# Optimization experiments

Measured on AMD Instinct MI355X. Metric: run time of the kernel, lower is better.

The kernel has to match this reference:

```python
import jax, jax.numpy as jnp
from jax import lax

D_MODEL = 2048
BATCH = 4
SEQ = 2048
DEPTH = 1
DEC_BATCH = 128
DEC_SEQ = 1

BR_W = D_MODEL // 2
N_BRANCH = 3
GMLP_GROUPS = 4
CHUNK = 128
LRU_BLOCKS = 8
LRU_BLOCK = BR_W // LRU_BLOCKS
CONV_W = 4
LRU_C = 8.0
N_MEM = 256
XA_HEADS = 4
XA_HEAD_DIM = BR_W // XA_HEADS
D_FF = 5632
IN_COLS = 5 * BR_W + N_BRANCH * D_MODEL
LN_EPS = 1e-5
ALPHA = (2.0 * DEPTH) ** 0.25
BETA = (8.0 * DEPTH) ** -0.25


def layer_norm(x, g, b):
    xf = x.astype(jnp.float32)
    mu = jnp.mean(xf, axis=-1, keepdims=True)
    var = jnp.mean(jnp.square(xf - mu), axis=-1, keepdims=True)
    return ((xf - mu) * lax.rsqrt(var + LN_EPS) * g.astype(jnp.float32) + b.astype(jnp.float32)).astype(x.dtype)


def swiglu_ffn(x, w_gu, w_down):
    g, u = jnp.split(x @ w_gu, 2, axis=-1)
    return (jax.nn.silu(g) * u) @ w_down


def chunk_spatial_gate(u, v, w_s, b_s):
    bsz, t, c = v.shape
    cl = min(t, CHUNK)
    pad = (-t) % cl
    vp = jnp.pad(v, ((0, 0), (0, pad), (0, 0)))
    nc = (t + pad) // cl
    vc = vp.reshape(bsz, nc, cl, GMLP_GROUPS, c // GMLP_GROUPS)
    mask = jnp.tril(jnp.ones((cl, cl), dtype=bool))
    w = jnp.where(mask, w_s[:, :cl, :cl], jnp.zeros((), w_s.dtype))
    s = jnp.einsum('gts,bnsgc->bntgc', w, vc) + b_s[:, :cl].T[None, None, :, :, None]
    s = s.reshape(bsz, nc * cl, c)[:, :t]
    return u * s


def causal_conv(x, buf, w, b):
    t = x.shape[1]
    xp = jnp.concatenate([buf.astype(x.dtype), x], axis=1)
    out = b
    for k in range(CONV_W):
        out = out + xp[:, k:k + t] * w[k]
    return out, xp[:, -(CONV_W - 1):]


def rg_lru(x, h0, w_a, b_a, w_x, b_x, lam):
    bsz, t, c = x.shape
    xb = x.reshape(bsz, t, LRU_BLOCKS, LRU_BLOCK)
    r = jax.nn.sigmoid((jnp.einsum('btki,kij->btkj', xb, w_a).reshape(bsz, t, c) + b_a).astype(jnp.float32))
    i = jax.nn.sigmoid((jnp.einsum('btki,kij->btkj', xb, w_x).reshape(bsz, t, c) + b_x).astype(jnp.float32))
    log_a = -LRU_C * r * jax.nn.softplus(-lam.astype(jnp.float32))
    a = jnp.exp(log_a)
    bterm = jnp.sqrt(-jnp.expm1(2.0 * log_a)) * (i * x.astype(jnp.float32))
    bterm = bterm.at[:, 0].add(a[:, 0] * h0.astype(jnp.float32))

    def combine(p, q):
        a1, b1 = p
        a2, b2 = q
        return a1 * a2, a2 * b1 + b2

    _, h = lax.associative_scan(combine, (a, bterm), axis=1)
    return h.astype(x.dtype), h[:, -1].astype(x.dtype)


def cross_attention(q, k, v):
    s = jnp.einsum('bthd,bmhd->bhtm', q, k).astype(jnp.float32) * (XA_HEAD_DIM ** -0.5)
    p = jax.nn.softmax(s, axis=-1).astype(v.dtype)
    return jnp.einsum('bhtm,bmhd->bthd', p, v)


def memory_kv(mem, g, b, w_kv):
    bsz = mem.shape[0]
    k, v = jnp.split(layer_norm(mem, g, b) @ w_kv, 2, axis=-1)
    return (k.reshape(bsz, N_MEM, XA_HEADS, XA_HEAD_DIM), v.reshape(bsz, N_MEM, XA_HEADS, XA_HEAD_DIM))


def token_mixer(x, mem_k, mem_v, conv_buf, h0, p):
    bsz, t, _ = x.shape
    z = x @ p['w_in']
    u, v, rx, rg, q, gl = jnp.split(z, [BR_W, 2 * BR_W, 3 * BR_W, 4 * BR_W, 5 * BR_W], axis=-1)
    u = jax.nn.gelu(u)
    v = layer_norm(jax.nn.gelu(v), p['gmlp_ln_g'], p['gmlp_ln_b'])
    y_gmlp = chunk_spatial_gate(u, v, p['gmlp_w_s'], p['gmlp_b_s'])
    xc, new_buf = causal_conv(rx, conv_buf, p['conv_w'], p['conv_b'])
    h, h_last = rg_lru(xc, h0, p['lru_w_a'], p['lru_b_a'], p['lru_w_x'], p['lru_b_x'], p['lru_lambda'])
    y_lru = jax.nn.gelu(rg) * h
    y_xa = cross_attention(q.reshape(bsz, t, XA_HEADS, XA_HEAD_DIM), mem_k, mem_v).reshape(bsz, t, BR_W)
    ys = jnp.stack([y_gmlp, y_lru, y_xa], axis=2)
    proj = jnp.einsum('btkc,kcd->btkd', ys, p['w_branch'])
    gates = jax.nn.sigmoid(gl.reshape(bsz, t, N_BRANCH, D_MODEL) + p['gate_b'])
    merged = jnp.einsum('btkd,btkd->btd', gates, proj)
    return merged @ p['w_out'], v, new_buf, h_last


def decoder_layer(x, mem_k, mem_v, conv_buf, h0, p):
    x = layer_norm(ALPHA * x + 0.5 * swiglu_ffn(x, p['ffn1_w_gu'], p['ffn1_w_down']), p['ln1_g'], p['ln1_b'])
    m, v_rows, new_buf, h_last = token_mixer(x, mem_k, mem_v, conv_buf, h0, p)
    x = layer_norm(ALPHA * x + m, p['ln2_g'], p['ln2_b'])
    x = layer_norm(ALPHA * x + 0.5 * swiglu_ffn(x, p['ffn2_w_gu'], p['ffn2_w_down']), p['ln3_g'], p['ln3_b'])
    return x, v_rows, new_buf, h_last


def _nrm(key, shape, scale):
    return scale * jax.random.normal(key, shape, jnp.float32)


def _gain(key, shape):
    return 1.0 + _nrm(key, shape, 0.02)


def setup_inputs(seed: int = 0) -> dict:
    key = jax.random.key(seed)
    ks = list(jax.random.split(key, 48))
    L, D = DEPTH, D_MODEL
    x_prompt = _nrm(ks[0], (BATCH, SEQ, D), 1.0)
    x_sample = _nrm(ks[1], (DEC_BATCH, DEC_SEQ, D), 1.0)
    mem_prompt = _nrm(ks[2], (BATCH, N_MEM, D), 1.0)
    cache_mem_k = _nrm(ks[3], (L, DEC_BATCH, N_MEM, XA_HEADS, XA_HEAD_DIM), 1.0)
    cache_mem_v = _nrm(ks[4], (L, DEC_BATCH, N_MEM, XA_HEADS, XA_HEAD_DIM), BETA)
    state_conv = _nrm(ks[5], (L, DEC_BATCH, CONV_W - 1, BR_W), 1.0)
    state_lru_h = _nrm(ks[6], (L, DEC_BATCH, BR_W), 0.5)
    ffn1_w_gu = _nrm(ks[7], (L, D, 2 * D_FF), BETA * D ** -0.5)
    ffn1_w_down = _nrm(ks[8], (L, D_FF, D), BETA * D_FF ** -0.5)
    ln1_g = _gain(ks[9], (L, D))
    ln1_b = _nrm(ks[10], (L, D), 0.02)
    w_in = _nrm(ks[11], (L, D, IN_COLS), D ** -0.5)
    gate_b = _nrm(ks[12], (L, N_BRANCH, D), 0.1)
    gmlp_ln_g = _gain(ks[13], (L, BR_W))
    gmlp_ln_b = _nrm(ks[14], (L, BR_W), 0.02)
    gmlp_w_s = _nrm(ks[15], (L, GMLP_GROUPS, CHUNK, CHUNK), CHUNK ** -0.5)
    gmlp_b_s = 1.0 + _nrm(ks[16], (L, GMLP_GROUPS, CHUNK), 0.1)
    conv_w = _nrm(ks[17], (L, CONV_W, BR_W), CONV_W ** -0.5)
    conv_b = _nrm(ks[18], (L, BR_W), 0.02)
    lru_w_a = _nrm(ks[19], (L, LRU_BLOCKS, LRU_BLOCK, LRU_BLOCK), LRU_BLOCK ** -0.5)
    lru_b_a = _nrm(ks[20], (L, BR_W), 0.02)
    lru_w_x = _nrm(ks[21], (L, LRU_BLOCKS, LRU_BLOCK, LRU_BLOCK), LRU_BLOCK ** -0.5)
    lru_b_x = _nrm(ks[22], (L, BR_W), 0.02)
    a_c = jax.random.uniform(ks[23], (L, BR_W), jnp.float32, 0.9, 0.999)
    a_base = a_c ** (1.0 / LRU_C)
    lru_lambda = jnp.log(a_base) - jnp.log1p(-a_base)
    mem_ln_g = _gain(ks[24], (L, D))
    mem_ln_b = _nrm(ks[25], (L, D), 0.02)
    w_mem_kv = jnp.concatenate([_nrm(ks[26], (L, D, BR_W), D ** -0.5),
                                _nrm(ks[27], (L, D, BR_W), BETA * D ** -0.5)], axis=-1)
    w_branch = _nrm(ks[28], (L, N_BRANCH, BR_W, D), BETA * BR_W ** -0.5)
    w_out = _nrm(ks[29], (L, D, D), BETA * D ** -0.5)
    ln2_g = _gain(ks[30], (L, D))
    ln2_b = _nrm(ks[31], (L, D), 0.02)
    ffn2_w_gu = _nrm(ks[32], (L, D, 2 * D_FF), BETA * D ** -0.5)
    ffn2_w_down = _nrm(ks[33], (L, D_FF, D), BETA * D_FF ** -0.5)
    ln3_g = _gain(ks[34], (L, D))
    ln3_b = _nrm(ks[35], (L, D), 0.02)
    return {'x_prompt': x_prompt, 'x_sample': x_sample, 'mem_prompt': mem_prompt,
            'cache_mem_k': cache_mem_k, 'cache_mem_v': cache_mem_v,
            'state_conv': state_conv, 'state_lru_h': state_lru_h,
            'ffn1_w_gu': ffn1_w_gu, 'ffn1_w_down': ffn1_w_down, 'ln1_g': ln1_g, 'ln1_b': ln1_b,
            'w_in': w_in, 'gate_b': gate_b, 'gmlp_ln_g': gmlp_ln_g, 'gmlp_ln_b': gmlp_ln_b,
            'gmlp_w_s': gmlp_w_s, 'gmlp_b_s': gmlp_b_s, 'conv_w': conv_w, 'conv_b': conv_b,
            'lru_w_a': lru_w_a, 'lru_b_a': lru_b_a, 'lru_w_x': lru_w_x, 'lru_b_x': lru_b_x,
            'lru_lambda': lru_lambda, 'mem_ln_g': mem_ln_g, 'mem_ln_b': mem_ln_b, 'w_mem_kv': w_mem_kv,
            'w_branch': w_branch, 'w_out': w_out, 'ln2_g': ln2_g, 'ln2_b': ln2_b,
            'ffn2_w_gu': ffn2_w_gu, 'ffn2_w_down': ffn2_w_down, 'ln3_g': ln3_g, 'ln3_b': ln3_b}


def reference(x_prompt, x_sample, mem_prompt, cache_mem_k, cache_mem_v, state_conv, state_lru_h,
              ffn1_w_gu, ffn1_w_down, ln1_g, ln1_b, w_in, gate_b, gmlp_ln_g, gmlp_ln_b, gmlp_w_s, gmlp_b_s,
              conv_w, conv_b, lru_w_a, lru_b_a, lru_w_x, lru_b_x, lru_lambda, mem_ln_g, mem_ln_b, w_mem_kv,
              w_branch, w_out, ln2_g, ln2_b, ffn2_w_gu, ffn2_w_down, ln3_g, ln3_b):
    xp, xs = x_prompt, x_sample
    bsz_p = x_prompt.shape[0]
    mk_p, mv_p, cb_p, hh_p, cb_s, hh_s, vr_s = [], [], [], [], [], [], []
    for l in range(DEPTH):
        p = {'ffn1_w_gu': ffn1_w_gu[l], 'ffn1_w_down': ffn1_w_down[l], 'ln1_g': ln1_g[l], 'ln1_b': ln1_b[l],
             'w_in': w_in[l], 'gate_b': gate_b[l], 'gmlp_ln_g': gmlp_ln_g[l], 'gmlp_ln_b': gmlp_ln_b[l],
             'gmlp_w_s': gmlp_w_s[l], 'gmlp_b_s': gmlp_b_s[l], 'conv_w': conv_w[l], 'conv_b': conv_b[l],
             'lru_w_a': lru_w_a[l], 'lru_b_a': lru_b_a[l], 'lru_w_x': lru_w_x[l], 'lru_b_x': lru_b_x[l],
             'lru_lambda': lru_lambda[l], 'w_branch': w_branch[l], 'w_out': w_out[l],
             'ln2_g': ln2_g[l], 'ln2_b': ln2_b[l], 'ffn2_w_gu': ffn2_w_gu[l], 'ffn2_w_down': ffn2_w_down[l],
             'ln3_g': ln3_g[l], 'ln3_b': ln3_b[l]}
        k_p, v_p = memory_kv(mem_prompt, mem_ln_g[l], mem_ln_b[l], w_mem_kv[l])
        zbuf = jnp.zeros((bsz_p, CONV_W - 1, BR_W), xp.dtype)
        zh = jnp.zeros((bsz_p, BR_W), xp.dtype)
        xp, _, nb_p, nh_p = decoder_layer(xp, k_p, v_p, zbuf, zh, p)
        xs, vrows_s, nb_s, nh_s = decoder_layer(xs, cache_mem_k[l], cache_mem_v[l], state_conv[l], state_lru_h[l], p)
        mk_p.append(k_p)
        mv_p.append(v_p)
        cb_p.append(nb_p)
        hh_p.append(nh_p)
        cb_s.append(nb_s)
        hh_s.append(nh_s)
        vr_s.append(vrows_s)
    return (xp, xs, jnp.stack(mk_p), jnp.stack(mv_p), jnp.stack(cb_p), jnp.stack(hh_p),
            jnp.stack(cb_s), jnp.stack(hh_s), jnp.stack(vr_s))
```

## Files before the change

### kernel.hip

```cpp
#include <hip/hip_runtime.h>
#include <hip/hip_cooperative_groups.h>
#include <cstdio>
#include <cstdint>
namespace cg = cooperative_groups;

#define LAS __attribute__((address_space(3)))
typedef unsigned short bf16_t;
typedef short bf16x8 __attribute__((ext_vector_type(8)));
typedef short bf16x4 __attribute__((ext_vector_type(4)));
typedef float f32x4 __attribute__((ext_vector_type(4)));
typedef float f32x2 __attribute__((ext_vector_type(2)));
typedef unsigned u32x4 __attribute__((ext_vector_type(4)));
typedef unsigned u32x2 __attribute__((ext_vector_type(2)));

constexpr int D = 2048, FF = 5632, BW = 1024, NZ = 11264;
constexpr int MP = 8192, MS = 128, MR = MP + MS, MPAD = 8448;
constexpr int SEQ = 2048, NB = 4, NMEM = 256, NH = 4, HD = 256;
constexpr float LN_EPS = 1e-5f;
constexpr float ALPHA = 1.189207115002721f;
constexpr int NTHREADS = 512, NWAVES = 8;

constexpr int XCD_BAR_WORDS_ = 3456;
constexpr size_t al256(size_t x) { return (x + 255) & ~(size_t)255; }
constexpr size_t WS_WGU1 = 0;
// ... 454 lines not shown
        } }
    LDS_WAIT(); asm volatile("" ::: "memory");
}
__device__ __forceinline__ void ln_row(const float* yrow, const float* g, const float* b, float* of, bf16_t* ob, int lane) {
    f32x4 v[8]; float s = 0.f;
#pragma unroll
    for (int j = 0; j < 8; ++j) { v[j] = *(const f32x4*)(yrow + 4 * lane + 256 * j); s += (v[j][0] + v[j][1]) + (v[j][2] + v[j][3]); }
    const float mean = wave_sum(s) * (1.f / D); float s2 = 0.f;
#pragma unroll
    for (int j = 0; j < 8; ++j) { v[j] = v[j] - mean; s2 += (v[j][0] * v[j][0] + v[j][1] * v[j][1]) + (v[j][2] * v[j][2] + v[j][3] * v[j][3]); }
    const float rstd = 1.0f / sqrtf(wave_sum(s2) * (1.f / D) + LN_EPS);
#pragma unroll
    for (int j = 0; j < 8; ++j) {
        const f32x4 gg = *(const f32x4*)(g + 4 * lane + 256 * j), bb = *(const f32x4*)(b + 4 * lane + 256 * j);
        const f32x4 o = v[j] * rstd * gg + bb;
        if (of) __builtin_nontemporal_store(o, (f32x4*)(of + 4 * lane + 256 * j));
        if (ob) { u32x2 w; w.x = cvt_pk_bf16(o[0], o[1]); w.y = cvt_pk_bf16(o[2], o[3]); *(u32x2*)(ob + 4 * lane + 256 * j) = w; }
    }
}

#define XB_TMO      128
#define XB_XCNT(j)  (256  + 64 * (j))
#define XB_XSUB(j)  (1280 + 64 * (j))
#define XB_XGEN(j)  (2304 + 64 * (j))
#define XB_TOP      3328
#define XB_TOPGEN   3392
#define XCD_BAR_WORDS 3456
#define XB_SPIN_CAP (1u << 22)
__device__ __forceinline__ unsigned xb_ld(unsigned* p)              { return __hip_atomic_load(p, __ATOMIC_RELAXED, __HIP_MEMORY_SCOPE_AGENT); }
__device__ __forceinline__ unsigned xb_add(unsigned* p, unsigned v) { return __hip_atomic_fetch_add(p, v, __ATOMIC_RELAXED, __HIP_MEMORY_SCOPE_AGENT); }
__device__ __forceinline__ unsigned xb_xcc_id() { return (unsigned)__builtin_amdgcn_s_getreg((3 << 11) | 20) & 0xFu; }
#define XB_SPIN(cond, bar) do { unsigned _sp = 0; while (cond) { __builtin_amdgcn_s_sleep(1); \
    if ((++_sp & 255u) == 0u) { if (xb_ld(&(bar)[XB_TMO])) break; if (_sp > XB_SPIN_CAP) { atomicAdd(&(bar)[XB_TMO], 1u); break; } } } } while (0)
struct XcdBarrier { unsigned* bar; unsigned x; volatile LAS unsigned* st; };
__device__ __forceinline__ XcdBarrier xcd_barrier_post(unsigned* bar, volatile LAS unsigned* st) {
    XcdBarrier b; b.bar = bar; b.x = xb_xcc_id(); b.st = st;
    if (threadIdx.x == 0) (void)xb_add(&bar[XB_XCNT(b.x)], 1u);
    return b;
}
__device__ __forceinline__ void xcd_barrier_complete(unsigned* bar, unsigned x, unsigned& nloc, unsigned& nx) {
    const unsigned G = gridDim.x * gridDim.y * gridDim.z;
    unsigned sum, cnt, mine, sp = 0u;
    for (;;) {
        sum = 0u; cnt = 0u; mine = 0u;
#pragma unroll
        for (unsigned j = 0; j < 16; ++j) { const unsigned c = xb_ld(&bar[XB_XCNT(j)]); sum += c; cnt += (c > 0u) ? 1u : 0u; mine = (j == x) ? c : mine; }
        if (sum == G) break;
        __builtin_amdgcn_s_sleep(1);
        if ((++sp & 255u) == 0u) { if (xb_ld(&bar[XB_TMO])) break; if (sp > XB_SPIN_CAP) { atomicAdd(&bar[XB_TMO], 1u); break; } }
    }
    nloc = mine > 0u ? mine : 1u; nx = cnt > 0u ? cnt : 1u;
}
__device__ __forceinline__ void xcd_barrier(const XcdBarrier& b) {
    asm volatile("s_waitcnt vmcnt(0)" ::: "memory");
    __syncthreads();
    if (threadIdx.x == 0) {
        unsigned* bar = b.bar;
        __builtin_amdgcn_s_waitcnt(0);
        unsigned nloc = b.st[0], nx = b.st[1];
        if (nloc == 0u) { xcd_barrier_complete(bar, b.x, nloc, nx); b.st[0] = nloc; b.st[1] = nx; }
        const unsigned old = xb_add(&bar[XB_XSUB(b.x)], 1u);
        const unsigned gen = old / nloc;
        if (old + 1u == (gen + 1u) * nloc) {
            __builtin_amdgcn_fence(__ATOMIC_RELEASE, "agent");
            asm volatile("s_waitcnt vmcnt(0)" ::: "memory");
            const unsigned og = xb_add(&bar[XB_TOP], 1u);
            const unsigned tg = og / nx;
            if (og + 1u == (tg + 1u) * nx) xb_add(&bar[XB_TOPGEN], 1u);
            else XB_SPIN(xb_ld(&bar[XB_TOPGEN]) == tg, bar);
            __builtin_amdgcn_fence(__ATOMIC_ACQUIRE, "agent");
            xb_add(&bar[XB_XGEN(b.x)], 1u);
            asm volatile("s_waitcnt vmcnt(0)" ::: "memory");
        } else {
            XB_SPIN(xb_ld(&bar[XB_XGEN(b.x)]) == gen, bar);
            __builtin_amdgcn_fence(__ATOMIC_ACQUIRE, "agent");
            asm volatile("s_waitcnt vmcnt(0)" ::: "memory");
        }
    }
    __syncthreads();
}

template <int MODE>
__device__ __forceinline__ void skinny(LAS unsigned char* lds, int bid, int G, int wave, int lane, const bf16_t* A, int lda, const bf16_t* Bt, int ldb, int K,
                                       float* Ys, const float* res, float alpha, float scale, const bf16_t* Zs, bf16_t* MBs,
                                       const float* rin, const float* lg, const float* lb, bf16_t* ybs, float* rout) {
    const int fr = lane & 15, fq = lane >> 4, tw = wave & 3, kh = wave >> 2;
    LAS f32x4* red = (LAS f32x4*)lds;
    for (int T0 = bid * 4; T0 < 1024; T0 += G * 4) {
        const int T = T0 + tw, rt = T >> 7, ct = T & 127;
        f32x4 tot = (f32x4){0.f, 0.f, 0.f, 0.f};
        if (MODE == 0) {
            const int kb = kh * (K / 2);
            const bf16_t* ap = A + (size_t)(rt * 16 + fr) * lda + kb + fq * 8;
            const bf16_t* bp = Bt + (size_t)(ct * 16 + fr) * ldb + kb + fq * 8;
#pragma unroll 16
            for (int ks = 0; ks < K / 64; ++ks) {
                const bf16x8 af = *(const bf16x8*)(ap + ks * 32), bfv = *(const bf16x8*)(bp + ks * 32);
                tot = __builtin_amdgcn_mfma_f32_16x16x32_bf16(bfv, af, tot, 0, 0, 0);
            }
        } else {
#pragma unroll
            for (int k = 0; k < 3; ++k) {
                const int kb = kh * (BW / 2);
                const bf16_t* ap = A + (size_t)(rt * 16 + fr) * lda + k * BW + kb + fq * 8;
                const bf16_t* bp = Bt + (size_t)k * D * BW + (size_t)(ct * 16 + fr) * ldb + kb + fq * 8;
                f32x4 acc = (f32x4){0.f, 0.f, 0.f, 0.f};
#pragma unroll 8
                for (int ks = 0; ks < BW / 64; ++ks) {
                    const bf16x8 af = *(const bf16x8*)(ap + ks * 32), bfv = *(const bf16x8*)(bp + ks * 32);
                    acc = __builtin_amdgcn_mfma_f32_16x16x32_bf16(bfv, af, acc, 0, 0, 0);
                }
                const u32x2 gw = *(const u32x2*)(Zs + (size_t)(rt * 16 + fr) * NZ + 5120 + k * 2048 + ct * 16 + 4 * fq);
                tot += acc * (f32x4){bflo(gw.x), bfhi(gw.x), bflo(gw.y), bfhi(gw.y)};
            }
        }
        if (kh == 1) red[tw * 64 + lane] = tot;
        __syncthreads();
        if (kh == 0) {
            tot += red[tw * 64 + lane];
            const size_t off = (size_t)(rt * 16 + fr) * D + ct * 16 + 4 * fq;
            if (MODE == 0) {
                f32x4 xv = *(const f32x4*)(res + off);
                if (rin) { const f32x2 st = ln_stats(*(const f32x2*)(rin + 2 * (rt * 16 + fr))); const int cc = ct * 16 + 4 * fq;
                    xv = (xv - st[0]) * (*(const f32x4*)(lg + cc) * st[1]) + *(const f32x4*)(lb + cc); }
                const f32x4 o = xv * alpha + tot * scale;
                *(f32x4*)(Ys + off) = o;
                if (ybs) { u32x2 w; w.x = cvt_pk_bf16(o[0], o[1]); w.y = cvt_pk_bf16(o[2], o[3]); *(u32x2*)(ybs + off) = w; }
                if (rout) { float ps = (o[0] + o[1]) + (o[2] + o[3]), pq = (o[0] * o[0] + o[1] * o[1]) + (o[2] * o[2] + o[3] * o[3]);
                    ps += __shfl_xor(ps, 16); pq += __shfl_xor(pq, 16); ps += __shfl_xor(ps, 32); pq += __shfl_xor(pq, 32);
                    if (fq == 0) { atomicAdd(rout + 2 * (rt * 16 + fr), ps); atomicAdd(rout + 2 * (rt * 16 + fr) + 1, pq); } }
            }
            else { u32x2 w; w.x = cvt_pk_bf16(tot[0], tot[1]); w.y = cvt_pk_bf16(tot[2], tot[3]); *(u32x2*)(MBs + off) = w; }
        }
        __syncthreads();
    }
}

#define WGU1 ((bf16_t*)(P.ws + WS_WGU1))
#define WD1 ((bf16_t*)(P.ws + WS_WD1))
#define WIN ((bf16_t*)(P.ws + WS_WIN))
#define WKV ((bf16_t*)(P.ws + WS_WKV))
#define WBR ((bf16_t*)(P.ws + WS_WBR))
#define WOUT ((bf16_t*)(P.ws + WS_WOUT))
#define WGU2 ((bf16_t*)(P.ws + WS_WGU2))
#define WD2 ((bf16_t*)(P.ws + WS_WD2))
#define WLRU ((bf16_t*)(P.ws + WS_WLRU))
#define WSP ((bf16_t*)(P.ws + WS_WSP))
#define XB ((bf16_t*)(P.ws + WS_XB))
#define Z ((bf16_t*)(P.ws + WS_ZH))
#define H ((bf16_t*)(P.ws + WS_ZH))
#define Y ((float*)(P.ws + WS_Y))
#define X1 ((float*)(P.ws + WS_X1))
#define CSUM ((float*)(P.ws + WS_CS))
#define GSB ((float*)(P.ws + WS_GSB))
#define YB2 ((bf16_t*)(P.ws + WS_X1))
#define RSUM ((float*)(P.ws + WS_RS))
#define VP ((bf16_t*)(P.ws + WS_VP))
#define HL ((float*)(P.ws + WS_HL))
#define AC ((float*)(P.ws + WS_AC))
#define SUM ((float*)(P.ws + WS_SUM))
#define YS ((bf16_t*)(P.ws + WS_YS))
#define MEMLN ((bf16_t*)(P.ws + WS_MEMLN))
#define KB ((bf16_t*)(P.ws + WS_KB))
#define VT ((bf16_t*)(P.ws + WS_VT))
__device__ __forceinline__ void p5d_sample_attn(const Params& P, LAS unsigned char* lds, int bid, int G, int tid_in) {
    int tid = tid_in; asm volatile("" : "+v"(tid));
    const int lane = tid & 63, wave = __builtin_amdgcn_readfirstlane(tid >> 6);

        LAS float* sS = (LAS float*)(lds + 131072);
        LAS float* sO = (LAS float*)(lds + 131072 + 1024);
        const int vb = (G % 8 == 0) ? (bid & 7) * (G >> 3) + (bid >> 3) : bid;
        for (int it = vb; it < 512; it += G) {
            const int b = it >> 2, h = it & 3;
            const u32x2 qw = *(const u32x2*)(Z + (size_t)(MP + b) * NZ + 4096 + h * HD + 4 * lane);
            const f32x4 q = (f32x4){bflo(qw.x), bfhi(qw.x), bflo(qw.y), bfhi(qw.y)};
            const float* kbase = P.in[I_CK] + ((size_t)(b * NMEM + 32 * wave) * NH + h) * HD + 4 * lane;
            const float* vbase = P.in[I_CV] + ((size_t)(b * NMEM + 32 * wave) * NH + h) * HD + 4 * lane;
            float d[32];
#pragma unroll
            for (int mi = 0; mi < 32; ++mi) {
                const f32x4 kv = __builtin_nontemporal_load((const f32x4*)(kbase + (size_t)mi * (NH * HD)));
                d[mi] = (kv[0] * q[0] + kv[1] * q[1]) + (kv[2] * q[2] + kv[3] * q[3]);
                if (mi == 15) asm volatile("" ::: "memory");
            }
#pragma unroll
            for (int i = 0; i < 16; ++i) { const bool hi = (lane & 32) != 0; const float snd = hi ? d[i] : d[i + 16], kp = hi ? d[i + 16] : d[i]; d[i] = kp + __shfl_xor(snd, 32); }
#pragma unroll
            for (int i = 0; i < 8; ++i) { const bool hi = (lane & 16) != 0; const float snd = hi ? d[i] : d[i + 8], kp = hi ? d[i + 8] : d[i]; d[i] = kp + __shfl_xor(snd, 16); }
#pragma unroll
            for (int i = 0; i < 4; ++i) { const bool hi = (lane & 8) != 0; const float snd = hi ? d[i] : d[i + 4], kp = hi ? d[i + 4] : d[i]; d[i] = kp + __shfl_xor(snd, 8); }
#pragma unroll
            for (int i = 0; i < 2; ++i) { const bool hi = (lane & 4) != 0; const float snd = hi ? d[i] : d[i + 2], kp = hi ? d[i + 2] : d[i]; d[i] = kp + __shfl_xor(snd, 4); }
            { const bool hi = (lane & 2) != 0; const float snd = hi ? d[0] : d[1], kp = hi ? d[1] : d[0]; d[0] = kp + __shfl_xor(snd, 2); }
            d[0] += __shfl_xor(d[0], 1);
            if ((lane & 1) == 0) sS[32 * wave + (lane >> 1)] = d[0] * 0.0625f;
            f32x4 vv[16];
#pragma unroll
            for (int mi = 0; mi < 16; ++mi) vv[mi] = __builtin_nontemporal_load((const f32x4*)(vbase + (size_t)mi * (NH * HD)));
            __syncthreads();
            float mx = fmaxf(fmaxf(sS[lane], sS[lane + 64]), fmaxf(sS[lane + 128], sS[lane + 192]));
            mx = wave_max(mx);
            float sm = __expf(sS[lane] - mx) + __expf(sS[lane + 64] - mx) + __expf(sS[lane + 128] - mx) + __expf(sS[lane + 192] - mx);
            sm = wave_sum(sm);
            const float inv = 1.0f / sm;
            f32x4 o = (f32x4){0.f, 0.f, 0.f, 0.f};
            f32x4 vw[16];
#pragma unroll
            for (int mi = 0; mi < 16; ++mi) vw[mi] = __builtin_nontemporal_load((const f32x4*)(vbase + (size_t)(16 + mi) * (NH * HD)));
#pragma unroll
            for (int mi = 0; mi < 16; ++mi) { const float p = __expf(sS[32 * wave + mi] - mx) * inv; o += vv[mi] * p; }
#pragma unroll
            for (int mi = 0; mi < 16; ++mi) { const float p = __expf(sS[32 * wave + 16 + mi] - mx) * inv; o += vw[mi] * p; }
            *(LAS f32x4*)(sO + wave * 256 + 4 * lane) = o;
            __syncthreads();
            if (tid < 256) {
                float a = 0.f;
#pragma unroll
                for (int w = 0; w < 8; ++w) a += sO[w * 256 + tid];
                YS[(size_t)(MP + b) * 3072 + 2048 + h * HD + tid] = (bf16_t)(cvt_pk_bf16(a, 0.f) & 0xffffu);
            }
            __syncthreads();
        }
}

__global__ void __launch_bounds__(NTHREADS, 2) fwd_kernel(Params P) {
    extern __shared__ __attribute__((aligned(16))) unsigned char lds_raw[];
    LAS unsigned char* lds = (LAS unsigned char*)lds_raw;
    cg::grid_group grid = cg::this_grid();
    const int tid = threadIdx.x, lane = tid & 63, wave = __builtin_amdgcn_readfirstlane(tid >> 6);
    const int G = gridDim.x, bid = blockIdx.x;
    const int gw = bid * NWAVES + wave, NGW = G * NWAVES;
    float* out = P.out;
    volatile LAS unsigned* bst = (volatile LAS unsigned*)(lds + LDS_BYTES - 64);
    if (tid == 0) { bst[0] = 0u; bst[1] = 0u; }
    __syncthreads();
    const XcdBarrier gbar = xcd_barrier_post((unsigned*)(P.ws + WS_BAR), bst);
#define GRID_BAR() xcd_barrier(gbar)

    if (PHON(0)) {
        LAS float* scr = (LAS float*)(lds + wave * 16384);
        constexpr int IT_GU = (D / 64) * (NZ / 32), IT_DN = (FF / 64) * (D / 32), IT_SQ = (D / 64) * (D / 32), IT_BR = (BW / 64) * (D / 32), IT_LR = 2 * 4;
        constexpr int IT_TOTAL = 3 * IT_GU + 2 * IT_DN + 2 * IT_SQ + 3 * IT_BR + 16 * IT_LR;
        for (int it = gw; it < IT_TOTAL; it += NGW) {
            int r = it; const float* W; bf16_t* WT; int N, ldk, mode = 0; const float* fg = nullptr; const float* fb = nullptr; float* cs = nullptr;
            if (r < IT_GU) { W = P.in[I_WIN]; WT = WIN; N = NZ; ldk = D; fg = P.in[I_LN1G]; fb = P.in[I_LN1B]; cs = CSUM; }
            else if ((r -= IT_GU) < IT_SQ) { W = P.in[I_WKV]; WT = WKV; N = D; ldk = D; }
            else if ((r -= IT_SQ) < 3 * IT_BR) { const int k = r / IT_BR; r -= k * IT_BR; W = P.in[I_WBR] + (size_t)k * BW * D; WT = WBR + (size_t)k * D * BW; N = D; ldk = BW; }
            else if ((r -= 3 * IT_BR) < IT_SQ) { W = P.in[I_WOUT]; WT = WOUT; N = D; ldk = D; }
            else if ((r -= IT_SQ) < IT_GU) { W = P.in[I_GU2]; WT = WGU2; N = NZ; ldk = D; mode = 1; fg = P.in[I_LN2G]; fb = P.in[I_LN2B]; cs = CSUM + 2 * NZ; }
            else if ((r -= IT_GU) < IT_DN) { W = P.in[I_DN2]; WT = WD2; N = D; ldk = FF; }
            else if ((r -= IT_DN) < 16 * IT_LR) { const int m = r / IT_LR; r -= m * IT_LR; const int k = m >> 1, x = m & 1;
                W = (x ? P.in[I_LWX] : P.in[I_LWA]) + (size_t)k * 128 * 128; WT = WLRU + (size_t)k * 256 * 128 + x * 128 * 128; N = 128; ldk = 128; }
            else if ((r -= 16 * IT_LR) < IT_DN) { W = P.in[I_DN1]; WT = WD1; N = D; ldk = FF; }
            else { r -= IT_DN; W = P.in[I_GU1]; WT = WGU1; N = NZ; ldk = D; mode = 1; }
            const int nblk = N / 32, kb = r / nblk, nb = r % nblk, n0 = 32 * nb;
            int dr = n0;
            if (mode == 1) dr = (n0 < FF) ? (n0 / 128) * 256 + (n0 % 128) : ((n0 - FF) / 128) * 256 + 128 + ((n0 - FF) % 128);
            transpose_item(W, N, WT, ldk, 64 * kb, n0, dr, scr, lane, fg, fb, cs);
        }
        for (int i = gw * 64 + lane; i < 4 * 128 * 128; i += NGW * 64) { const int t = (i >> 7) & 127, s = i & 127; const float w = P.in[I_WS][i]; WSP[i] = (bf16_t)(cvt_pk_bf16(s <= t ? w : 0.f, 0.f) & 0xffffu); }
        for (size_t i = (size_t)gw * 64 + lane; i < (size_t)MPAD * D / 8; i += (size_t)NGW * 64) {
            const size_t e = i * 8; const int r = (int)(e / D);
            u32x4 w = (u32x4){0u, 0u, 0u, 0u};
            if (r < MR) { const float* src = (r < MP) ? P.in[I_XP] + e : P.in[I_XS] + (e - (size_t)MP * D);
                const f32x4 a = __builtin_nontemporal_load((const f32x4*)src), b = __builtin_nontemporal_load((const f32x4*)(src + 4));
                w.x = cvt_pk_bf16(a[0], a[1]); w.y = cvt_pk_bf16(a[2], a[3]); w.z = cvt_pk_bf16(b[0], b[1]); w.w = cvt_pk_bf16(b[2], b[3]); }
            *(u32x4*)(XB + e) = w;
        }
        for (int r = gw; r < 1024; r += NGW) ln_row(P.in[I_MEM] + (size_t)r * D, P.in[I_MLNG], P.in[I_MLNB], nullptr, MEMLN + (size_t)r * D, lane);
    }
    if (P.ws == nullptr) grid.sync();
    GRID_BAR();

    if (PHON(1)) {
        pg8::PlainSched S{XB, WGU1, 33, 44, D, D, G, bid};
        pg8::EpiSwiglu E{H, FF, nullptr, nullptr};
        pg8::gemm_phase<pg8::PlainSched, pg8::EpiSwiglu, true, true>(lds, D, D, D, S, E);
    }
    GRID_BAR();
    if (PHON(2)) {
        skinny<0>(lds, bid, G, wave, lane, H + (size_t)MP * FF, FF, WD1, FF, FF, Y + (size_t)MP * D, P.in[I_XS], ALPHA, 0.5f, nullptr, nullptr, nullptr, nullptr, nullptr, XB + (size_t)MP * D, RSUM + 2 * (size_t)MP);
        pg8::PlainSched S{H, WD1, 32, 8, FF, FF, G, bid};
        pg8::EpiResid E{Y, P.in[I_XP], nullptr, nullptr, nullptr, ALPHA, 0.5f, XB, RSUM, true};
        pg8::gemm_phase<pg8::PlainSched, pg8::EpiResid, true, true>(lds, FF, FF, FF, S, E);
    }
    GRID_BAR();

    if (PHON(4)) {
        LAS float* gbl = (LAS float*)(lds + 131072);
        for (int i = tid; i < 3 * D / 4; i += NTHREADS) *(LAS f32x4*)(gbl + 4 * i) = *(const f32x4*)(P.in[I_GATEB] + 4 * i);
        __syncthreads();
        pg8::WinSched S{XB, WIN, MEMLN, WKV, G, bid};
        pg8::EpiWin E{Z, gbl, out + O_MK, out + O_MV, KB, VT, RSUM, CSUM};
        pg8::gemm_phase<pg8::WinSched, pg8::EpiWin, true, true>(lds, D, D, D, S, E);
    }
    GRID_BAR();

    const bool dfirst_ = ((bid >> 5) & 1) != 0;
    if (dfirst_ && PHON(8)) p5d_sample_attn(P, lds, bid, G, tid);
    if (PHON(5)) for (int r = gw; r < MR; r += NGW) {
        const bf16_t* zr = Z + (size_t)r * NZ + 1024;
        float v[16]; float s = 0.f;
#pragma unroll
        for (int h = 0; h < 2; ++h) { const u32x4 w = *(const u32x4*)(zr + 8 * lane + 512 * h);
            v[8 * h + 0] = bflo(w.x); v[8 * h + 1] = bfhi(w.x); v[8 * h + 2] = bflo(w.y); v[8 * h + 3] = bfhi(w.y); v[8 * h + 4] = bflo(w.z); v[8 * h + 5] = bfhi(w.z); v[8 * h + 6] = bflo(w.w); v[8 * h + 7] = bfhi(w.w); }
#pragma unroll
        for (int j = 0; j < 16; ++j) s += v[j];
        const float mean = wave_sum(s) * (1.f / BW); float s2 = 0.f;
#pragma unroll
        for (int j = 0; j < 16; ++j) { v[j] -= mean; s2 += v[j] * v[j]; }
        const float rstd = 1.0f / sqrtf(wave_sum(s2) * (1.f / BW) + LN_EPS);
#pragma unroll
        for (int h = 0; h < 2; ++h) {
            const int c0 = 8 * lane + 512 * h; float o[8];
#pragma unroll
            for (int j = 0; j < 8; ++j) o[j] = v[8 * h + j] * rstd * P.in[I_GLNG][c0 + j] + P.in[I_GLNB][c0 + j];
            u32x4 w; w.x = cvt_pk_bf16(o[0], o[1]); w.y = cvt_pk_bf16(o[2], o[3]); w.z = cvt_pk_bf16(o[4], o[5]); w.w = cvt_pk_bf16(o[6], o[7]);
            *(u32x4*)(VP + (size_t)r * BW + c0) = w;
            if (r >= MP) { float* ov = out + O_VS + (size_t)(r - MP) * BW + c0; *(f32x4*)ov = (f32x4){o[0], o[1], o[2], o[3]}; *(f32x4*)(ov + 4) = (f32x4){o[4], o[5], o[6], o[7]}; }
        }
    }
    if (PHON(6)) {
        LAS bf16_t* XCB = (LAS bf16_t*)lds;
        LAS float* AARR = (LAS float*)lds;
        LAS float* XCF = (LAS float*)(lds + 65536);
        for (int it = bid; it < 65 * 8; it += G) {
            const int c = it >> 3, k = it & 7; const bool smp = (c == 64);
            const int r0 = c * 128, ch0 = k * 128;
            int lane_o = lane; asm volatile("" : "+v"(lane_o));
            const int fr = lane_o & 15, fq = lane_o >> 4, rh = wave >> 2, cq = wave & 3;
            bf16x8 wfr[4][4];
            {
                const bf16_t* wb = WLRU + (size_t)k * 256 * 128;
#pragma unroll
                for (int ct = 0; ct < 4; ++ct)
#pragma unroll
                    for (int ks = 0; ks < 4; ++ks) wfr[ct][ks] = *(const bf16x8*)(wb + (size_t)((ct >> 1) * 128 + 32 * cq + 16 * (ct & 1) + fr) * 128 + ks * 32 + fq * 8);
            }
            LAS float* prm = (LAS float*)(lds + 131072 + 4096);
            if (tid < 128) { prm[tid] = P.in[I_LBA][ch0 + tid]; prm[128 + tid] = P.in[I_LBX][ch0 + tid]; prm[256 + tid] = __logf(1.0f + __expf(-P.in[I_LAM][ch0 + tid])); }
            {
                const int c4 = (tid & 31) * 4, rg = tid >> 5;
                const int ch = ch0 + c4;
                const f32x4 w0 = *(const f32x4*)(P.in[I_CONVW] + 0 * BW + ch), w1 = *(const f32x4*)(P.in[I_CONVW] + 1 * BW + ch), w2 = *(const f32x4*)(P.in[I_CONVW] + 2 * BW + ch), w3 = *(const f32x4*)(P.in[I_CONVW] + 3 * BW + ch);
                const f32x4 cb = *(const f32x4*)(P.in[I_CONVB] + ch);
                if (!smp) {
                    const bool first = ((c & 15) == 0);
                    const int rs = rg * 8;
                    const bool hist = !(first && rs == 0);
                    u32x2 zr[11];
#pragma unroll
                    for (int i = 0; i < 11; ++i) { zr[i] = (u32x2){0u, 0u}; if (i >= 3 || hist) zr[i] = *(const u32x2*)(Z + (size_t)(r0 + rs - 3 + i) * NZ + 2048 + ch); }
#define ZF(i) ((f32x4){bflo(zr[i].x), bfhi(zr[i].x), bflo(zr[i].y), bfhi(zr[i].y)})
#pragma unroll
                    for (int i = 0; i < 8; ++i) {
                        const int row = rs + i;
                        const f32x4 x0 = ZF(i + 3);
                        const f32x4 xc = cb + w3 * x0 + w2 * ZF(i + 2) + w1 * ZF(i + 1) + w0 * ZF(i);
                        *(LAS f32x4*)(XCF + row * 128 + c4) = xc;
                        u32x2 w; w.x = cvt_pk_bf16(xc[0], xc[1]); w.y = cvt_pk_bf16(xc[2], xc[3]);
                        *(LAS u32x2*)(XCB + row * 136 + c4) = w;
                        if ((c & 15) == 15 && row >= 125) *(f32x4*)(out + O_CP + (size_t)((c >> 4) * 3 + (row - 125)) * BW + ch) = x0;
                    }
#undef ZF
                } else {
#pragma unroll 4
                    for (int i = 0; i < 8; ++i) {
                        const int row = rg * 8 + i;
                        const float* sc = P.in[I_SCONV] + (size_t)row * 3 * BW + ch;
                        const f32x4 b0 = *(const f32x4*)sc, b1 = *(const f32x4*)(sc + BW), b2 = *(const f32x4*)(sc + 2 * BW);
                        const u32x2 a = *(const u32x2*)(Z + (size_t)(MP + row) * NZ + 2048 + ch);
                        const f32x4 x0 = (f32x4){bflo(a.x), bfhi(a.x), bflo(a.y), bfhi(a.y)};
                        const f32x4 xc = cb + w3 * x0 + w2 * b2 + w1 * b1 + w0 * b0;
                        *(LAS f32x4*)(XCF + row * 128 + c4) = xc;
                        u32x2 w; w.x = cvt_pk_bf16(xc[0], xc[1]); w.y = cvt_pk_bf16(xc[2], xc[3]);
                        *(LAS u32x2*)(XCB + row * 136 + c4) = w;
                        float* oc = out + O_CS + (size_t)row * 3 * BW + ch;
                        *(f32x4*)oc = b1; *(f32x4*)(oc + BW) = b2; *(f32x4*)(oc + 2 * BW) = x0;
                    }
                }
            }
            __syncthreads();
            f32x4 ga[4][4];
#pragma unroll
            for (int rt = 0; rt < 4; ++rt)
#pragma unroll
                for (int ct = 0; ct < 4; ++ct) ga[rt][ct] = (f32x4){0.f, 0.f, 0.f, 0.f};
#pragma unroll
            for (int rt = 0; rt < 4; ++rt) {
                bf16x8 af[4];
#pragma unroll
                for (int ks = 0; ks < 4; ++ks) af[ks] = *(const LAS bf16x8*)(XCB + (64 * rh + 16 * rt + fr) * 136 + ks * 32 + fq * 8);
#pragma unroll
                for (int ct = 0; ct < 4; ++ct)
#pragma unroll
                    for (int ks = 0; ks < 4; ++ks) ga[rt][ct] = __builtin_amdgcn_mfma_f32_16x16x32_bf16(af[ks], wfr[ct][ks], ga[rt][ct], 0, 0, 0);
            }
            __syncthreads();
            if (smp) {
#pragma unroll
                for (int cl = 0; cl < 2; ++cl) {
                    const int chl = 32 * cq + 16 * cl + fr, chg = ch0 + chl;
#pragma unroll
                    for (int rt = 0; rt < 4; ++rt)
#pragma unroll
                        for (int j = 0; j < 4; ++j) {
                            const int row = 64 * rh + 16 * rt + 4 * fq + j; const size_t o = (size_t)row * BW + chg;
                            GSB[o] = ga[rt][cl][j]; GSB[(size_t)MS * BW + o] = ga[rt][2 + cl][j]; GSB[(size_t)2 * MS * BW + o] = XCF[row * 128 + chl];
                        }
                }
            } else {
#pragma unroll
            for (int cl = 0; cl < 2; ++cl) {
                const int chl = 32 * cq + 16 * cl + fr;
                const float ba = prm[chl], bx = prm[128 + chl], sp = prm[256 + chl];
#pragma unroll
                for (int rt = 0; rt < 4; ++rt)
#pragma unroll
                    for (int j = 0; j < 4; ++j) {
                        const int row = 64 * rh + 16 * rt + 4 * fq + j;
                        const float rr = sigmoidf_(ga[rt][cl][j] + ba), ii = sigmoidf_(ga[rt][2 + cl][j] + bx);
                        const float la = -8.0f * rr * sp;
                        const float a = __expf(la);
                        const float xc = XCF[row * 128 + chl];
                        const float bt = __builtin_amdgcn_sqrtf(fmaxf(1.0f - a * a, 0.f)) * (ii * xc);
                        AARR[row * 128 + chl] = a; XCF[row * 128 + chl] = bt;
                    }
            }
            }
            __syncthreads();
            if (!smp) {
                {
                    LAS float* segA = (LAS float*)(lds + 131072); LAS float* segH = segA + 512;
                    const int seg = tid >> 7, chn = tid & 127;
                    float h = 0.f, pa = 1.f;
#pragma unroll 8
                    for (int i = 0; i < 32; ++i) { const int o = (32 * seg + i) * 128 + chn; const float a = AARR[o], b = XCF[o]; h = a * h + b; pa *= a; XCF[o] = h; AARR[o] = pa; }
                    segA[tid] = pa; segH[tid] = h;
                    __syncthreads();
                    float cA = 1.f, cH = 0.f;
                    for (int sg = 0; sg < seg; ++sg) { const float sa = segA[sg * 128 + chn]; cH = sa * cH + segH[sg * 128 + chn]; cA *= sa; }
                    if (seg > 0) {
#pragma unroll 8
                        for (int i = 0; i < 32; ++i) { const int o = (32 * seg + i) * 128 + chn; const float hl = XCF[o], pc = AARR[o]; XCF[o] = hl + pc * cH; AARR[o] = pc * cA; }
                    }
                    if (seg == 3) { SUM[(size_t)(c * 2 + 0) * BW + ch0 + chn] = pa * cA; SUM[(size_t)(c * 2 + 1) * BW + ch0 + chn] = h + pa * cH; }
                }
                __syncthreads();
#pragma unroll
                for (int i = 0; i < 8; ++i) { const int e = (i * 512 + tid) * 4, row = e >> 7, cc = e & 127;
                    *(f32x4*)(HL + (size_t)(r0 + row) * BW + ch0 + cc) = *(const LAS f32x4*)(XCF + e);
                    *(f32x4*)(AC + (size_t)(r0 + row) * BW + ch0 + cc) = *(const LAS f32x4*)(AARR + e); }
            }
            __syncthreads();
        }
    }
    if (PHON(7)) for (int it = bid; it < 256; it += G) {
        const int b = it >> 6, h = (it >> 4) & 3, qt = it & 15;
        int lane_o = lane; asm volatile("" : "+v"(lane_o));
        const int fr = lane_o & 15, fq = lane_o >> 4;
        const int row0 = b * SEQ + qt * 128 + wave * 16;
        bf16x8 qf[8];
#pragma unroll
        for (int ks = 0; ks < 8; ++ks) qf[ks] = *(const bf16x8*)(Z + (size_t)(row0 + fr) * NZ + 4096 + h * HD + ks * 32 + fq * 8);
        f32x4 s[16];
        LAS bf16_t* KL = (LAS bf16_t*)lds;
        __syncthreads();
        {
            const bf16_t* kb = KB + (size_t)(b * NMEM) * 1024 + h * HD;
            u32x4 t[16];
#pragma unroll
            for (int i = 0; i < 16; ++i) { const int e = tid + i * NTHREADS, m = e >> 5, c8 = (e & 31) * 8; t[i] = *(const u32x4*)(kb + (size_t)m * 1024 + c8); }
#pragma unroll
            for (int i = 0; i < 16; ++i) { const int e = tid + i * NTHREADS, m = e >> 5, c8 = (e & 31) * 8; *(LAS u32x4*)(KL + m * 264 + c8) = t[i]; }
        }
        asm volatile("" ::: "memory");
        u32x4 tv[16];
        {
            const bf16_t* vt0 = VT + (size_t)(h * HD) * 1024 + b * NMEM;
#pragma unroll
            for (int i = 0; i < 16; ++i) { const int e = tid + i * NTHREADS, dd = e >> 5, c8 = (e & 31) * 8; tv[i] = *(const u32x4*)(vt0 + (size_t)dd * 1024 + c8); }
        }
        __syncthreads();
#pragma unroll
        for (int mt = 0; mt < 16; ++mt) {
            s[mt] = (f32x4){0.f, 0.f, 0.f, 0.f};
#pragma unroll
            for (int ks = 0; ks < 8; ++ks) {
                const bf16x8 kf = *(const LAS bf16x8*)(KL + (mt * 16 + fr) * 264 + ks * 32 + fq * 8);
                s[mt] = __builtin_amdgcn_mfma_f32_16x16x32_bf16(kf, qf[ks], s[mt], 0, 0, 0);
            }
        }
        __syncthreads();
#pragma unroll
        for (int i = 0; i < 16; ++i) { const int e = tid + i * NTHREADS, dd = e >> 5, c8 = (e & 31) * 8; *(LAS u32x4*)(KL + dd * 264 + c8) = tv[i]; }
        float mx = -3.0e38f;
#pragma unroll
        for (int mt = 0; mt < 16; ++mt) mx = fmaxf(mx, fmaxf(fmaxf(s[mt][0], s[mt][1]), fmaxf(s[mt][2], s[mt][3])));
        mx = fmaxf(mx, __shfl_xor(mx, 16)); mx = fmaxf(mx, __shfl_xor(mx, 32));
        float sm = 0.f;
#pragma unroll
        for (int mt = 0; mt < 16; ++mt)
#pragma unroll
            for (int j = 0; j < 4; ++j) { const float p = __expf((s[mt][j] - mx) * 0.0625f); s[mt][j] = p; sm += p; }
        sm += __shfl_xor(sm, 16); sm += __shfl_xor(sm, 32);
        const float inv = 1.0f / sm;
        bf16x8 pf[8];
#pragma unroll
        for (int ks = 0; ks < 8; ++ks) {
            u32x4 w; w.x = cvt_pk_bf16(s[2 * ks][0], s[2 * ks][1]); w.y = cvt_pk_bf16(s[2 * ks][2], s[2 * ks][3]); w.z = cvt_pk_bf16(s[2 * ks + 1][0], s[2 * ks + 1][1]); w.w = cvt_pk_bf16(s[2 * ks + 1][2], s[2 * ks + 1][3]);
            pf[ks] = __builtin_bit_cast(bf16x8, w);
        }
        __syncthreads();
#pragma unroll 4
        for (int dt = 0; dt < 16; ++dt) {
            f32x4 o = (f32x4){0.f, 0.f, 0.f, 0.f};
#pragma unroll
            for (int ks = 0; ks < 8; ++ks) {
                const LAS bf16_t* vp = KL + (dt * 16 + fr) * 264 + ks * 32 + 4 * fq;
                const u32x2 lo = *(const LAS u32x2*)vp, hi = *(const LAS u32x2*)(vp + 16);
                const u32x4 w = (u32x4){lo.x, lo.y, hi.x, hi.y};
                o = __builtin_amdgcn_mfma_f32_16x16x32_bf16(__builtin_bit_cast(bf16x8, w), pf[ks], o, 0, 0, 0);
            }
            u32x2 w; w.x = cvt_pk_bf16(o[0] * inv, o[1] * inv); w.y = cvt_pk_bf16(o[2] * inv, o[3] * inv);
            *(u32x2*)(YS + (size_t)(row0 + fr) * 3072 + 2048 + h * HD + dt * 16 + 4 * fq) = w;
        }
    }
    if (!dfirst_ && PHON(8)) p5d_sample_attn(P, lds, bid, G, tid);
    GRID_BAR();

    if (PHON(9)) for (int it = bid; it < 256; it += G) {
        const int c = it >> 2, rq = it & 3, n = c & 15, cb = c & ~15;
        const int ch = 2 * tid;
        f32x2 carry = (f32x2){0.f, 0.f};
        {
            f32x2 pa[15], hh[15];
#pragma unroll
            for (int j = 0; j < 15; ++j) { pa[j] = (f32x2){1.f, 1.f}; hh[j] = (f32x2){0.f, 0.f};
                if (j < n) { pa[j] = *(const f32x2*)(SUM + (size_t)((cb + j) * 2 + 0) * BW + ch); hh[j] = *(const f32x2*)(SUM + (size_t)((cb + j) * 2 + 1) * BW + ch); } }
#pragma unroll
            for (int j = 0; j < 15; ++j) carry = pa[j] * carry + hh[j];
        }
#pragma unroll 16
        for (int i = 0; i < 32; ++i) {
            const int r = c * 128 + rq * 32 + i;
            const f32x2 hl = __builtin_nontemporal_load((const f32x2*)(HL + (size_t)r * BW + ch)), ac = __builtin_nontemporal_load((const f32x2*)(AC + (size_t)r * BW + ch));
            const f32x2 hv = hl + ac * carry;
            const unsigned rw = *(const unsigned*)(Z + (size_t)r * NZ + 3072 + ch);
            *(unsigned*)(YS + (size_t)r * 3072 + 1024 + ch) = cvt_pk_bf16(bflo(rw) * hv[0], bfhi(rw) * hv[1]);
            if (n == 15 && rq == 3 && i == 31) *(f32x2*)(out + O_HP + (size_t)(c >> 4) * BW + ch) = hv;
        }
    }
    if (PHON(9)) for (int e = bid * NTHREADS + tid; e < MS * BW; e += G * NTHREADS) {
        const int row = e >> 10, ch = e & (BW - 1);
        const float rr = sigmoidf_(GSB[e] + P.in[I_LBA][ch]), ii = sigmoidf_(GSB[(size_t)MS * BW + e] + P.in[I_LBX][ch]);
        const float la = -8.0f * rr * __logf(1.0f + __expf(-P.in[I_LAM][ch]));
        const float a = __expf(la);
        const float h = a * P.in[I_SLRU][e] + __builtin_amdgcn_sqrtf(fmaxf(1.0f - a * a, 0.f)) * (ii * GSB[(size_t)2 * MS * BW + e]);
        out[O_HS + e] = h;
        const float rgv = bf2f(Z[(size_t)(MP + row) * NZ + 3072 + ch]);
        YS[(size_t)(MP + row) * 3072 + 1024 + ch] = (bf16_t)(cvt_pk_bf16(rgv * h, 0.f) & 0xffffu);
    }
    if (PHON(10)) {
        LAS bf16_t* VL = (LAS bf16_t*)lds;
        for (int e = bid * NTHREADS + tid; e < MS * BW / 2; e += G * NTHREADS) {
            const int r = e / (BW / 2), c2 = (e % (BW / 2)) * 2, g = c2 >> 8;
            const float w00 = P.in[I_WS][(size_t)g * 128 * 128], b0 = P.in[I_BS][g * 128];
            const unsigned vw = *(const unsigned*)(VP + (size_t)(MP + r) * BW + c2), uw = *(const unsigned*)(Z + (size_t)(MP + r) * NZ + c2);
            *(unsigned*)(YS + (size_t)(MP + r) * 3072 + c2) = cvt_pk_bf16(bflo(uw) * (w00 * bflo(vw) + b0), bfhi(uw) * (w00 * bfhi(vw) + b0));
        }
        for (int it = bid; it < 256; it += G) {
            const int g = it & 3, cn = it >> 2;
            const int r0 = cn * 128;
            __syncthreads();
            {
                u32x4 vt8[8];
#pragma unroll
                for (int i = 0; i < 8; ++i) { const int e = tid + i * NTHREADS, s = e >> 5, c8 = (e & 31) * 8; vt8[i] = *(const u32x4*)(VP + (size_t)(r0 + s) * BW + g * 256 + c8); }
#pragma unroll
                for (int i = 0; i < 8; ++i) { const int e = tid + i * NTHREADS, s = e >> 5, c8 = (e & 31) * 8; *(LAS u32x4*)(VL + s * 264 + c8) = vt8[i]; }
            }
            __syncthreads();
            const int fr = lane & 15, fq = lane >> 4;
            bf16x8 vf[2][4];
#pragma unroll
            for (int ct = 0; ct < 2; ++ct)
#pragma unroll
                for (int ks = 0; ks < 4; ++ks) {
                    bf16x8 t;
#pragma unroll
                    for (int j = 0; j < 8; ++j) t[j] = (short)VL[(ks * 32 + fq * 8 + j) * 264 + (2 * wave + ct) * 16 + fr];
                    vf[ct][ks] = t;
                }
            const bf16_t* wsp = WSP + (size_t)g * 128 * 128;
            u32x2 uwp[8][2];
#pragma unroll
            for (int tt = 0; tt < 8; ++tt)
#pragma unroll
                for (int ct = 0; ct < 2; ++ct) uwp[tt][ct] = *(const u32x2*)(Z + (size_t)(r0 + tt * 16 + fr) * NZ + g * 256 + (2 * wave + ct) * 16 + 4 * fq);
#pragma unroll
            for (int tt = 0; tt < 8; ++tt) {
                f32x4 o0 = (f32x4){0.f, 0.f, 0.f, 0.f}, o1 = o0;
#pragma unroll
                for (int ks = 0; ks < 4; ++ks) {
                    const bf16x8 wf = *(const bf16x8*)(wsp + (size_t)(tt * 16 + fr) * 128 + ks * 32 + fq * 8);
                    o0 = __builtin_amdgcn_mfma_f32_16x16x32_bf16(vf[0][ks], wf, o0, 0, 0, 0);
                    o1 = __builtin_amdgcn_mfma_f32_16x16x32_bf16(vf[1][ks], wf, o1, 0, 0, 0);
                }
                if ((tt & 3) == 3) asm volatile("" ::: "memory");
                const int t = tt * 16 + fr; const float bs = P.in[I_BS][g * 128 + t];
                const size_t r = (size_t)(r0 + t);
#pragma unroll
                for (int ct = 0; ct < 2; ++ct) {
                    const f32x4 o = ct ? o1 : o0;
                    const int cc = g * 256 + (2 * wave + ct) * 16 + 4 * fq;
                    const u32x2 uw = uwp[tt][ct];
                    u32x2 w; w.x = cvt_pk_bf16(bflo(uw.x) * (o[0] + bs), bfhi(uw.x) * (o[1] + bs)); w.y = cvt_pk_bf16(bflo(uw.y) * (o[2] + bs), bfhi(uw.y) * (o[3] + bs));
                    *(u32x2*)(YS + r * 3072 + cc) = w;
                }
            }
        }
        __syncthreads();
    }
    GRID_BAR();

    if (PHON(11)) {
        skinny<1>(lds, bid, G, wave, lane, YS + (size_t)MP * 3 * BW, 3 * BW, WBR, BW, BW, nullptr, nullptr, 0.f, 0.f, Z + (size_t)MP * NZ, XB + (size_t)MP * D, nullptr, nullptr, nullptr, nullptr, nullptr);
        pg8::BranchSched S{YS, WBR, G, bid};
        pg8::EpiMerge E{Z, XB};
        pg8::gemm_phase<pg8::BranchSched, pg8::EpiMerge, true, true>(lds, BW, 3 * BW, BW, S, E);
    }
    GRID_BAR();
    if (PHON(12)) {
        skinny<0>(lds, bid, G, wave, lane, XB + (size_t)MP * D, D, WOUT, D, D, Y + (size_t)MP * D, Y + (size_t)MP * D, ALPHA, 1.0f, nullptr, nullptr, RSUM + 2 * (size_t)MP, P.in[I_LN1G], P.in[I_LN1B], YB2 + (size_t)MP * D, RSUM + 2 * (size_t)(MPAD + MP));
        pg8::PlainSched S{XB, WOUT, 32, 8, D, D, G, bid};
        pg8::EpiResid E{Y, Y, RSUM, P.in[I_LN1G], P.in[I_LN1B], ALPHA, 1.0f, YB2, RSUM + 2 * (size_t)MPAD, false};
        pg8::gemm_phase<pg8::PlainSched, pg8::EpiResid, true, true>(lds, D, D, D, S, E);
    }
    GRID_BAR();
    if (PHON(14)) {
        pg8::PlainSched S{YB2, WGU2, 33, 44, D, D, G, bid};
        pg8::EpiSwiglu E{H, FF, RSUM + 2 * (size_t)MPAD, CSUM + 2 * NZ};
        pg8::gemm_phase<pg8::PlainSched, pg8::EpiSwiglu, true, true>(lds, D, D, D, S, E);
    }
    GRID_BAR();
    if (PHON(15)) {
        skinny<0>(lds, bid, G, wave, lane, H + (size_t)MP * FF, FF, WD2, FF, FF, Y + (size_t)MP * D, Y + (size_t)MP * D, ALPHA, 0.5f, nullptr, nullptr, RSUM + 2 * (size_t)(MPAD + MP), P.in[I_LN2G], P.in[I_LN2B], nullptr, nullptr);
        pg8::PlainSched S{H, WD2, 32, 8, FF, FF, G, bid};
        pg8::EpiResid E{Y, Y, RSUM + 2 * (size_t)MPAD, P.in[I_LN2G], P.in[I_LN2B], ALPHA, 0.5f, nullptr, nullptr, false};
        pg8::gemm_phase<pg8::PlainSched, pg8::EpiResid, true, true>(lds, FF, FF, FF, S, E);
    }
    GRID_BAR();
    if (PHON(16)) for (int r = gw; r < MR; r += NGW) ln_row(Y + (size_t)r * D, P.in[I_LN3G], P.in[I_LN3B], out + O_Y + (size_t)r * D, nullptr, lane);
}

extern "C" void kernel_launch(void* const* d_in, const int* in_sizes, int n_in, void* d_out, int out_size, void* d_ws, size_t ws_size, hipStream_t stream) {
    static int grid = 0;
    if (grid == 0) {
        if (n_in != 35 || (size_t)out_size != O_END || ws_size < WS_END) { fprintf(stderr, "kernel_launch: unexpected shapes: n_in %d out %d (want %zu) ws %zu (need %zu)\n", n_in, out_size, (size_t)O_END, ws_size, (size_t)WS_END); grid = -1; return; }
        int dev = 0, cus = 0, per_cu = 0;
        hipGetDevice(&dev);
        hipDeviceGetAttribute(&cus, hipDeviceAttributeMultiprocessorCount, dev);
        hipFuncSetAttribute((const void*)fwd_kernel, hipFuncAttributeMaxDynamicSharedMemorySize, LDS_BYTES);
        hipOccupancyMaxActiveBlocksPerMultiprocessor(&per_cu, (const void*)fwd_kernel, NTHREADS, LDS_BYTES);
        if (per_cu < 1) { fprintf(stderr, "kernel_launch: occupancy query says %d blocks/CU\n", per_cu); per_cu = 1; }
        (void)hipGetLastError();
        grid = cus;
    }
    if (grid < 0) return;
    Params p{};
    for (int i = 0; i < 35; ++i) p.in[i] = (const float*)d_in[i];
    p.out = (float*)d_out; p.ws = (unsigned char*)d_ws;
    (void)hipMemsetAsync((char*)d_ws + WS_BAR, 0, WS_GSB - WS_BAR, stream);
    void* args[] = {&p};
    hipError_t e = hipLaunchCooperativeKernel((const void*)fwd_kernel, dim3(grid), dim3(NTHREADS), args, LDS_BYTES, stream);
    if (e != hipSuccess) fprintf(stderr, "cooperative launch failed: %s (grid %d)\n", hipGetErrorString(e), grid);
}
```

Before: 1.902 ms.

## Pre-multiply RG-LRU gate into bf16 intermediates and vectorize carry-fixup pass

The chunked-scan phase now multiplies the local state and cumulative decay by the gate branch before storing, and writes them as bf16 instead of fp32. This halves the intermediate traffic and removes the gate reload from the fixup phase. The fixup phase uses 4-wide channel vectors with each thread covering 16 rows, and the final hidden state is rebuilt from the chunk summaries. Storing gate-multiplied products in bf16 adds rounding error in the recurrent output.

```diff
diff --git a/kernel.hip b/kernel.hip
--- a/kernel.hip
+++ b/kernel.hip
@@ -630,6 +630,8 @@
 #define Y ((float*)(P.ws + WS_Y))
 #define X1 ((float*)(P.ws + WS_X1))
 #define CSUM ((float*)(P.ws + WS_CS))
+#define U1 ((bf16_t*)(P.ws + WS_HL))
+#define U2 ((bf16_t*)(P.ws + WS_AC))
 #define GSB ((float*)(P.ws + WS_GSB))
 #define YB2 ((bf16_t*)(P.ws + WS_X1))
 #define RSUM ((float*)(P.ws + WS_RS))
@@ -925,10 +927,17 @@
                     if (seg == 3) { SUM[(size_t)(c * 2 + 0) * BW + ch0 + chn] = pa * cA; SUM[(size_t)(c * 2 + 1) * BW + ch0 + chn] = h + pa * cH; }
                 }
                 __syncthreads();
-#pragma unroll
-                for (int i = 0; i < 8; ++i) { const int e = (i * 512 + tid) * 4, row = e >> 7, cc = e & 127;
-                    *(f32x4*)(HL + (size_t)(r0 + row) * BW + ch0 + cc) = *(const LAS f32x4*)(XCF + e);
-                    *(f32x4*)(AC + (size_t)(r0 + row) * BW + ch0 + cc) = *(const LAS f32x4*)(AARR + e); }
+                {
+                    u32x2 rgz[8];
+#pragma unroll
+                    for (int i = 0; i < 8; ++i) { const int e = (i * 512 + tid) * 4, row = e >> 7, cc = e & 127; rgz[i] = *(const u32x2*)(Z + (size_t)(r0 + row) * NZ + 3072 + ch0 + cc); }
+#pragma unroll
+                    for (int i = 0; i < 8; ++i) { const int e = (i * 512 + tid) * 4, row = e >> 7, cc = e & 127;
+                        const f32x4 g4 = (f32x4){bflo(rgz[i].x), bfhi(rgz[i].x), bflo(rgz[i].y), bfhi(rgz[i].y)};
+                        const f32x4 a1 = g4 * *(const LAS f32x4*)(XCF + e), a2 = g4 * *(const LAS f32x4*)(AARR + e);
+                        u32x2 w1, w2; w1.x = cvt_pk_bf16(a1[0], a1[1]); w1.y = cvt_pk_bf16(a1[2], a1[3]); w2.x = cvt_pk_bf16(a2[0], a2[1]); w2.y = cvt_pk_bf16(a2[2], a2[3]);
+                        *(u32x2*)(U1 + (size_t)(r0 + row) * BW + ch0 + cc) = w1; *(u32x2*)(U2 + (size_t)(r0 + row) * BW + ch0 + cc) = w2; }
+                }
             }
             __syncthreads();
         }
@@ -1009,24 +1018,30 @@
 
     if (PHON(9)) for (int it = bid; it < 256; it += G) {
         const int c = it >> 2, rq = it & 3, n = c & 15, cb = c & ~15;
-        const int ch = 2 * tid;
-        f32x2 carry = (f32x2){0.f, 0.f};
+        const int ch = 4 * (tid & 255), rhf = tid >> 8;
+        f32x4 carry = (f32x4){0.f, 0.f, 0.f, 0.f};
         {
-            f32x2 pa[15], hh[15];
-#pragma unroll
-            for (int j = 0; j < 15; ++j) { pa[j] = (f32x2){1.f, 1.f}; hh[j] = (f32x2){0.f, 0.f};
-                if (j < n) { pa[j] = *(const f32x2*)(SUM + (size_t)((cb + j) * 2 + 0) * BW + ch); hh[j] = *(const f32x2*)(SUM + (size_t)((cb + j) * 2 + 1) * BW + ch); } }
+            f32x4 pa[15], hh[15];
+#pragma unroll
+            for (int j = 0; j < 15; ++j) { pa[j] = (f32x4){1.f, 1.f, 1.f, 1.f}; hh[j] = (f32x4){0.f, 0.f, 0.f, 0.f};
+                if (j < n) { pa[j] = *(const f32x4*)(SUM + (size_t)((cb + j) * 2 + 0) * BW + ch); hh[j] = *(const f32x4*)(SUM + (size_t)((cb + j) * 2 + 1) * BW + ch); } }
 #pragma unroll
             for (int j = 0; j < 15; ++j) carry = pa[j] * carry + hh[j];
         }
-#pragma unroll 16
-        for (int i = 0; i < 32; ++i) {
-            const int r = c * 128 + rq * 32 + i;
-            const f32x2 hl = __builtin_nontemporal_load((const f32x2*)(HL + (size_t)r * BW + ch)), ac = __builtin_nontemporal_load((const f32x2*)(AC + (size_t)r * BW + ch));
-            const f32x2 hv = hl + ac * carry;
-            const unsigned rw = *(const unsigned*)(Z + (size_t)r * NZ + 3072 + ch);
-            *(unsigned*)(YS + (size_t)r * 3072 + 1024 + ch) = cvt_pk_bf16(bflo(rw) * hv[0], bfhi(rw) * hv[1]);
-            if (n == 15 && rq == 3 && i == 31) *(f32x2*)(out + O_HP + (size_t)(c >> 4) * BW + ch) = hv;
+        const int rbase = c * 128 + rq * 32 + rhf * 16;
+        u32x2 v1[16], v2[16];
+#pragma unroll
+        for (int i = 0; i < 16; ++i) { v1[i] = *(const u32x2*)(U1 + (size_t)(rbase + i) * BW + ch); v2[i] = *(const u32x2*)(U2 + (size_t)(rbase + i) * BW + ch); }
+#pragma unroll
+        for (int i = 0; i < 16; ++i) {
+            const f32x4 a1 = (f32x4){bflo(v1[i].x), bfhi(v1[i].x), bflo(v1[i].y), bfhi(v1[i].y)}, a2 = (f32x4){bflo(v2[i].x), bfhi(v2[i].x), bflo(v2[i].y), bfhi(v2[i].y)};
+            const f32x4 y = a1 + a2 * carry;
+            u32x2 w; w.x = cvt_pk_bf16(y[0], y[1]); w.y = cvt_pk_bf16(y[2], y[3]);
+            *(u32x2*)(YS + (size_t)(rbase + i) * 3072 + 1024 + ch) = w;
+        }
+        if (n == 15 && rq == 3 && rhf == 1) {
+            const f32x4 pe = *(const f32x4*)(SUM + (size_t)(c * 2 + 0) * BW + ch), he = *(const f32x4*)(SUM + (size_t)(c * 2 + 1) * BW + ch);
+            *(f32x4*)(out + O_HP + (size_t)(c >> 4) * BW + ch) = he + pe * carry;
         }
     }
     if (PHON(9)) for (int e = bid * NTHREADS + tid; e < MS * BW; e += G * NTHREADS) {
```

New measurement: 1.886 ms, median of 2. Within noise of the previous version (-0.9%).
